# Kernel tuning notes

Hardware: AMD Instinct MI355X
Metric: run time of the kernel (lower is better)

The kernel has to match this reference:

```python
"""Hybrid autoregressive decoder trunk: 4 post-norm (DeepNorm) layers.

Even layers: multi-head latent attention (MLA, low-rank KV + decoupled rotary key)
and forgetting attention (FoX) run as parallel head groups behind ONE combined input
projection and ONE output projection. Odd layers: sliding-window grouped-query
attention (window 128) with learned per-head attention sinks and rotary q/k.
Every branch carries a SiLU gate path of its own width (Mamba-block style) that
multiplies the branch output before the output projection.
Residual update: x <- LayerNorm(alpha * x + mixer(x)).

Input  x: (BATCH, SEQ, D_MODEL) float32
Output  : (BATCH, SEQ, D_MODEL)
"""
import jax, jax.numpy as jnp
from jax import lax
import numpy as np

D_MODEL = 1024
BATCH = 4
SEQ = 4096
DEPTH = 4

ROPE_THETA = 10000.0
QBLK = 128
MLA_HEADS = 8
MLA_NOPE = 64
MLA_ROPE = 32
MLA_V = 64
MLA_Q_RANK = 256
MLA_KV_RANK = 128
FOX_HEADS = 8
FOX_DIM = 64
SWA_HEADS = 16
SWA_KV_HEADS = 2
SWA_DIM = 64
WINDOW = 128

RMS_EPS = 1e-6
LN_EPS = 1e-5
ALPHA = (2 * DEPTH) ** 0.25
BETA = (8 * DEPTH) ** -0.25

EVEN_WIDTH = MLA_HEADS * MLA_V + FOX_HEADS * FOX_DIM
ODD_WIDTH = SWA_HEADS * SWA_DIM
EVEN_SIZES = (MLA_Q_RANK, MLA_KV_RANK, MLA_ROPE, FOX_HEADS * FOX_DIM,
              FOX_HEADS * FOX_DIM, FOX_HEADS * FOX_DIM, FOX_HEADS, EVEN_WIDTH)
EVEN_IN = sum(EVEN_SIZES)
EVEN_V_START = MLA_Q_RANK + MLA_KV_RANK + MLA_ROPE + 2 * FOX_HEADS * FOX_DIM
ODD_SIZES = (SWA_HEADS * SWA_DIM, SWA_KV_HEADS * SWA_DIM, SWA_KV_HEADS * SWA_DIM, ODD_WIDTH)
ODD_IN = sum(ODD_SIZES)
ODD_V_START = SWA_HEADS * SWA_DIM + SWA_KV_HEADS * SWA_DIM
N_EVEN = (DEPTH + 1) // 2
N_ODD = DEPTH // 2


def _split(h, sizes):
    cuts = [int(c) for c in np.cumsum(sizes)[:-1]]
    return jnp.split(h, cuts, axis=-1)


def _heads(t, n_heads):
    b, s, _ = t.shape
    return t.reshape(b, s, n_heads, -1).transpose(0, 2, 1, 3)


def _merge(t):
    b, h, s, d = t.shape
    return t.transpose(0, 2, 1, 3).reshape(b, s, h * d)


def rms_norm(t, g):
    tf = t.astype(jnp.float32)
    tf = tf * lax.rsqrt(jnp.mean(tf * tf, axis=-1, keepdims=True) + RMS_EPS)
    return (tf * g.astype(jnp.float32)).astype(t.dtype)


def layer_norm(t, g, b):
    tf = t.astype(jnp.float32)
    mu = jnp.mean(tf, axis=-1, keepdims=True)
    var = jnp.mean(jnp.square(tf - mu), axis=-1, keepdims=True)
    y = (tf - mu) * lax.rsqrt(var + LN_EPS) * g.astype(jnp.float32) + b.astype(jnp.float32)
    return y.astype(t.dtype)


def rope(t, pos):
    d = t.shape[-1]
    inv = ROPE_THETA ** (-jnp.arange(0, d, 2, dtype=jnp.float32) / d)
    ang = pos.astype(jnp.float32)[:, None] * inv[None, :]
    cos, sin = jnp.cos(ang), jnp.sin(ang)
    t1, t2 = jnp.split(t.astype(jnp.float32), 2, axis=-1)
    return jnp.concatenate([t1 * cos - t2 * sin, t2 * cos + t1 * sin], axis=-1).astype(t.dtype)


def causal_block_attention(q, k, v, scale, cum_logf=None):
    """Causal softmax attention swept over 128-query blocks.
    q, k: (B, H, S, Dk); v: (B, H, S, Dv); cum_logf: optional (B, H, S) float32
    cumulative log forget gates, adding c[t] - c[s] to logit[t, s]."""
    b, h, s, dk = q.shape
    dv = v.shape[-1]
    nb = s // QBLK
    qb = q.reshape(b, h, nb, QBLK, dk).transpose(2, 0, 1, 3, 4)
    kpos = jnp.arange(s)
    idx = jnp.arange(nb)

    def block(args):
        if cum_logf is None:
            q_i, i = args
        else:
            q_i, c_i, i = args
        sc = jnp.einsum('bhqd,bhkd->bhqk', q_i, k,
                        preferred_element_type=jnp.float32) * scale
        if cum_logf is not None:
            sc = sc + c_i[..., :, None] - cum_logf[..., None, :]
        qpos = i * QBLK + jnp.arange(QBLK)
        mask = kpos[None, :] <= qpos[:, None]
        sc = jnp.where(mask, sc, -jnp.inf)
        p = jax.nn.softmax(sc, axis=-1)
        return jnp.einsum('bhqk,bhkd->bhqd', p.astype(v.dtype), v)

    if cum_logf is None:
        xs = (qb, idx)
    else:
        cb = cum_logf.reshape(b, h, nb, QBLK).transpose(2, 0, 1, 3)
        xs = (qb, cb, idx)
    out = lax.map(block, xs)
    return out.transpose(1, 2, 0, 3, 4).reshape(b, h, s, dv)


def sliding_window_sink_attention(q, k, v, sinks):
    """Banded causal GQA: position t attends s with 0 <= t - s < WINDOW, plus a
    learned per-head sink logit in the softmax denominator.
    q: (B, H, S, D); k, v: (B, Hkv, S, D); sinks: (H,)"""
    b, h, s, d = q.shape
    hkv = k.shape[1]
    g = h // hkv
    nb = s // QBLK
    scale = d ** -0.5
    qb = q.reshape(b, hkv, g, nb, QBLK, d).transpose(3, 0, 1, 2, 4, 5)
    pad = ((0, 0), (0, 0), (QBLK, 0), (0, 0))
    kp = jnp.pad(k, pad)
    vp = jnp.pad(v, pad)
    sink = sinks.astype(jnp.float32).reshape(1, hkv, g, 1, 1)

    def block(args):
        q_i, i = args
        start = i * QBLK
        k_i = lax.dynamic_slice_in_dim(kp, start, 2 * QBLK, axis=2)
        v_i = lax.dynamic_slice_in_dim(vp, start, 2 * QBLK, axis=2)
        sc = jnp.einsum('bkgqd,bkjd->bkgqj', q_i, k_i,
                        preferred_element_type=jnp.float32) * scale
        qpos = start + jnp.arange(QBLK)
        kpos = start - QBLK + jnp.arange(2 * QBLK)
        diff = qpos[:, None] - kpos[None, :]
        mask = (diff >= 0) & (diff < WINDOW) & (kpos[None, :] >= 0)
        sc = jnp.where(mask, sc, -jnp.inf)
        logits = jnp.concatenate(
            [sc, jnp.broadcast_to(sink, sc.shape[:-1] + (1,))], axis=-1)
        p = jax.nn.softmax(logits, axis=-1)[..., :-1]
        return jnp.einsum('bkgqj,bkjd->bkgqd', p.astype(v.dtype), v_i)

    out = lax.map(block, (qb, jnp.arange(nb)))
    return out.transpose(1, 2, 3, 0, 4, 5).reshape(b, h, s, d)


def even_mixer(x, w_in, q_norm, w_uq, kv_norm, w_ukv, b_f, w_out, pos):
    b, s, _ = x.shape
    h = x @ w_in
    cq, ckv, k_pe, fq, fk, fv, f_logit, gate = _split(h, EVEN_SIZES)
    q = (rms_norm(cq, q_norm) @ w_uq).reshape(b, s, MLA_HEADS, MLA_NOPE + MLA_ROPE)
    q = q.transpose(0, 2, 1, 3)
    q_nope, q_pe = q[..., :MLA_NOPE], rope(q[..., MLA_NOPE:], pos)
    kv = (rms_norm(ckv, kv_norm) @ w_ukv).reshape(b, s, MLA_HEADS, MLA_NOPE + MLA_V)
    kv = kv.transpose(0, 2, 1, 3)
    k_nope, v_mla = kv[..., :MLA_NOPE], kv[..., MLA_NOPE:]
    k_pe = rope(k_pe[:, None], pos)
    q_mla = jnp.concatenate([q_nope, q_pe], axis=-1)
    k_mla = jnp.concatenate(
        [k_nope, jnp.broadcast_to(k_pe, (b, MLA_HEADS, s, MLA_ROPE))], axis=-1)
    o_mla = causal_block_attention(q_mla, k_mla, v_mla, (MLA_NOPE + MLA_ROPE) ** -0.5)
    log_f = jax.nn.log_sigmoid((f_logit + b_f).astype(jnp.float32))
    cum = lax.cumsum(log_f, axis=1).transpose(0, 2, 1)
    o_fox = causal_block_attention(_heads(fq, FOX_HEADS), _heads(fk, FOX_HEADS),
                                   _heads(fv, FOX_HEADS), FOX_DIM ** -0.5, cum)
    o = jnp.concatenate([_merge(o_mla), _merge(o_fox)], axis=-1)
    return (o * jax.nn.silu(gate)) @ w_out


def odd_mixer(x, w_in, sinks, w_out, pos):
    h = x @ w_in
    q, k, v, gate = _split(h, ODD_SIZES)
    q = rope(_heads(q, SWA_HEADS), pos)
    k = rope(_heads(k, SWA_KV_HEADS), pos)
    v = _heads(v, SWA_KV_HEADS)
    o = _merge(sliding_window_sink_attention(q, k, v, sinks))
    return (o * jax.nn.silu(gate)) @ w_out


def setup_inputs(seed: int = 0) -> dict:
    key = jax.random.key(seed)
    ks = jax.random.split(key, 16)
    nrm = jax.random.normal
    even_in_scale = jnp.ones((EVEN_IN,), jnp.float32).at[
        EVEN_V_START:EVEN_V_START + FOX_HEADS * FOX_DIM].set(BETA)
    ukv_scale = jnp.tile(jnp.concatenate([jnp.ones((MLA_NOPE,), jnp.float32),
                                          jnp.full((MLA_V,), BETA, jnp.float32)]), MLA_HEADS)
    odd_in_scale = jnp.ones((ODD_IN,), jnp.float32).at[
        ODD_V_START:ODD_V_START + SWA_KV_HEADS * SWA_DIM].set(BETA)
    return {
        "x": nrm(ks[0], (BATCH, SEQ, D_MODEL), jnp.float32),
        "even_w_in": nrm(ks[1], (N_EVEN, D_MODEL, EVEN_IN), jnp.float32) * D_MODEL ** -0.5 * even_in_scale,
        "even_q_norm": 1.0 + 0.02 * nrm(ks[2], (N_EVEN, MLA_Q_RANK), jnp.float32),
        "even_w_uq": nrm(ks[3], (N_EVEN, MLA_Q_RANK, MLA_HEADS * (MLA_NOPE + MLA_ROPE)), jnp.float32) * MLA_Q_RANK ** -0.5,
        "even_kv_norm": 1.0 + 0.02 * nrm(ks[4], (N_EVEN, MLA_KV_RANK), jnp.float32),
        "even_w_ukv": nrm(ks[5], (N_EVEN, MLA_KV_RANK, MLA_HEADS * (MLA_NOPE + MLA_V)), jnp.float32) * MLA_KV_RANK ** -0.5 * ukv_scale,
        "even_b_f": jax.random.uniform(ks[6], (N_EVEN, FOX_HEADS), jnp.float32, 1.0, 6.0),
        "even_w_out": nrm(ks[7], (N_EVEN, EVEN_WIDTH, D_MODEL), jnp.float32) * EVEN_WIDTH ** -0.5 * BETA,
        "even_ln_g": 1.0 + 0.02 * nrm(ks[8], (N_EVEN, D_MODEL), jnp.float32),
        "even_ln_b": 0.02 * nrm(ks[9], (N_EVEN, D_MODEL), jnp.float32),
        "odd_w_in": nrm(ks[10], (N_ODD, D_MODEL, ODD_IN), jnp.float32) * D_MODEL ** -0.5 * odd_in_scale,
        "odd_sinks": 0.5 * nrm(ks[11], (N_ODD, SWA_HEADS), jnp.float32),
        "odd_w_out": nrm(ks[12], (N_ODD, ODD_WIDTH, D_MODEL), jnp.float32) * ODD_WIDTH ** -0.5 * BETA,
        "odd_ln_g": 1.0 + 0.02 * nrm(ks[13], (N_ODD, D_MODEL), jnp.float32),
        "odd_ln_b": 0.02 * nrm(ks[14], (N_ODD, D_MODEL), jnp.float32),
    }


def reference(x, even_w_in, even_q_norm, even_w_uq, even_kv_norm, even_w_ukv, even_b_f,
              even_w_out, even_ln_g, even_ln_b, odd_w_in, odd_sinks, odd_w_out,
              odd_ln_g, odd_ln_b):
    pos = jnp.arange(x.shape[1])
    for layer in range(DEPTH):
        j = layer // 2
        if layer % 2 == 0:
            y = even_mixer(x, even_w_in[j], even_q_norm[j], even_w_uq[j], even_kv_norm[j],
                           even_w_ukv[j], even_b_f[j], even_w_out[j], pos)
            x = layer_norm(ALPHA * x + y, even_ln_g[j], even_ln_b[j])
        else:
            y = odd_mixer(x, odd_w_in[j], odd_sinks[j], odd_w_out[j], pos)
            x = layer_norm(ALPHA * x + y, odd_ln_g[j], odd_ln_b[j])
    return x
```

## Files before the change

kernel.hip:

```cpp
#include <hip/hip_runtime.h>
#include <cstdio>
#include <cstdint>

#ifndef MK_N_LAUNCHES
#define MK_N_LAUNCHES 19
#endif

#define LAS __attribute__((address_space(3)))
typedef unsigned short bf16_t;
typedef short bf16x8 __attribute__((ext_vector_type(8)));
typedef short s16x4 __attribute__((ext_vector_type(4)));
typedef float f32x4 __attribute__((ext_vector_type(4)));
typedef float f32x2 __attribute__((ext_vector_type(2)));
typedef float f32x16 __attribute__((ext_vector_type(16)));
typedef unsigned u32x4 __attribute__((ext_vector_type(4)));
typedef unsigned u32x2 __attribute__((ext_vector_type(2)));

constexpr int NWAVES = 8;
constexpr int MTOK = 16384, DMODEL = 1024, SEQ = 4096, NBATCH = 4, DEPTH = 4;
constexpr int EVEN_IN = 2984, EVEN_INP = 3072, ODD_IN = 2304;
constexpr float RMS_EPS = 1e-6f, LN_EPS = 1e-5f;
constexpr float ALPHA = 1.6817928305074290f;
constexpr float LOG2E = 1.4426950408889634f;
constexpr float SC_MLA = 0.10206207261596575f * LOG2E;
constexpr float SC_64 = 0.125f * LOG2E;

constexpr size_t MiB = 1u << 20;
constexpr size_t WS_CTL = 0, CTL_ZERO_BYTES = 1 * MiB;
constexpr size_t WS_TABS = 1 * MiB;
constexpr size_t WS_TABM = 2 * MiB;
constexpr size_t WS_LOGF = 2 * MiB + 512 * 1024;
constexpr size_t WS_CUM = 3 * MiB;
constexpr size_t WS_SSQ = 3 * MiB + 512 * 1024;
constexpr size_t WS_W = 4 * MiB;
constexpr size_t W_INE = 0, W_UP = 6 * MiB, W_OUTE = 7 * MiB, W_INO = 9 * MiB, W_OUTO = 14 * MiB, W_LAYER = 16 * MiB;
constexpr size_t WS_XB = 36 * MiB;
constexpr size_t WS_G = 68 * MiB;
constexpr size_t WS_HA = 100 * MiB;
constexpr size_t WS_QM = 116 * MiB;
constexpr size_t WS_KM = 140 * MiB;
constexpr size_t WS_VM = 164 * MiB;
constexpr size_t WS_FQ = 180 * MiB, WS_FK = 196 * MiB, WS_FV = 212 * MiB;
constexpr size_t WS_QS = 116 * MiB;
constexpr size_t WS_KS = 148 * MiB, WS_VS = 152 * MiB;
constexpr size_t WS_END = 228 * MiB;

constexpr int RING_BYTES = 131072;
constexpr int LDS_BYTES = 147456;

__device__ __forceinline__ unsigned cvt_pk_bf16(float lo, float hi) { unsigned r; asm volatile("v_cvt_pk_bf16_f32 %0, %1, %2" : "=v"(r) : "v"(lo), "v"(hi)); return r; }
__device__ __forceinline__ float bf_lo(unsigned w) { return __uint_as_float(w << 16); }
__device__ __forceinline__ float bf_hi(unsigned w) { return __uint_as_float(w & 0xffff0000u); }
__device__ __forceinline__ u32x4 pack8(f32x4 a, f32x4 b) { u32x4 w; w.x = cvt_pk_bf16(a[0], a[1]); w.y = cvt_pk_bf16(a[2], a[3]); w.z = cvt_pk_bf16(b[0], b[1]); w.w = cvt_pk_bf16(b[2], b[3]); return w; }
__device__ __forceinline__ float silu_f(float g) { return g * __builtin_amdgcn_rcpf(1.0f + __expf(-g)); }
__device__ __forceinline__ float logsigmoid_f(float v) { return fminf(v, 0.f) - log1pf(__expf(-fabsf(v))); }
__device__ __forceinline__ float shx(float v, int mask, int lane) { return __int_as_float(__builtin_amdgcn_ds_bpermute((lane ^ mask) << 2, __float_as_int(v))); }
__device__ __forceinline__ float swap32_max(float v) { auto rr = __builtin_amdgcn_permlane32_swap(__float_as_uint(v), __float_as_uint(v), false, false); return fmaxf(__uint_as_float(rr[0]), __uint_as_float(rr[1])); }
__device__ __forceinline__ float swap32_add(float v) { auto rr = __builtin_amdgcn_permlane32_swap(__float_as_uint(v), __float_as_uint(v), false, false); return __uint_as_float(rr[0]) + __uint_as_float(rr[1]); }
#define LDS_WAIT() asm volatile("s_waitcnt lgkmcnt(0)" ::: "memory")
#define VM_WAIT() asm volatile("s_waitcnt vmcnt(0)" ::: "memory")
__device__ __forceinline__ void rope8(f32x4& v0, f32x4& v1, const f32x4 c0, const f32x4 c1) {
    const float a0 = v0[0], b0 = v0[1], a1 = v0[2], b1 = v0[3], a2 = v1[0], b2 = v1[1], a3 = v1[2], b3 = v1[3];
    v0[0] = a0 * c0[0] - b0 * c0[1]; v0[1] = b0 * c0[0] + a0 * c0[1];
    v0[2] = a1 * c0[2] - b1 * c0[3]; v0[3] = b1 * c0[2] + a1 * c0[3];
    v1[0] = a2 * c1[0] - b2 * c1[1]; v1[1] = b2 * c1[0] + a2 * c1[1];
    v1[2] = a3 * c1[2] - b3 * c1[3]; v1[3] = b3 * c1[2] + a3 * c1[3];
}

namespace pg8 {
constexpr int BM = 256, BK = 64, HALF = 128, HTB = HALF * BK * 2, STAGE_BYTES = 8 * HTB, NXCD = 8, WGM = 8;
__host__ __device__ __forceinline__ int lds_byte(int r, int c) { const int st = (r >> 4) * 2 + (c >> 5), rr = r & 15, cc = c & 31, ob = rr * 64 + cc * 2; return st * 1024 + (ob ^ (((ob >> 9) & 1) << 5)); }
__host__ __device__ __forceinline__ void stage_rc(int b, int& R, int& C) { const int st = b / 1024, sb = b % 1024, swz = sb ^ (((sb >> 9) & 1) << 5); R = (st >> 1) * 16 + swz / 64; C = (st & 1) * 32 + (swz % 64) / 2; }
__host__ __device__ __forceinline__ int perm32(int rho) { const int n = rho >> 4, i = rho & 15; return 8 * (i >> 2) + 4 * n + (i & 3); }

struct Unit { int pm, pn; };
struct Gemm { const bf16_t* A; const bf16_t* Bt; int M, N, K, lda, split_pn, split_off; };

struct StaticOrder {
    int nM, nN, nwg, G, c;
    __host__ __device__ void init(int M, int N, int G_, int c_) { nM = M / BM; nN = N / BM; nwg = nM * nN; G = G_; c = c_; }
    __host__ __device__ bool next(int i, Unit& u) const {
        const long L = (long)i * G + c; if (L >= nwg) return false;
        int wgid = (int)L; { const int q = nwg / NXCD, r = nwg % NXCD, xcd = wgid % NXCD, off = wgid / NXCD; wgid = (xcd < r ? xcd * (q + 1) : r * (q + 1) + (xcd - r) * q) + off; }
        const int nig = WGM * nN, gid = wgid / nig, fm = gid * WGM, gsz = (nM - fm) < WGM ? (nM - fm) : WGM;
        u.pm = fm + ((wgid % nig) % gsz); u.pn = (wgid % nig) / gsz; return true;
    }
};

template <class Epi, bool ALIGN_EPI>
__device__ __forceinline__ void gemm_phase(LAS unsigned char* lds, const Gemm g, const StaticOrder& S, const Epi& E) {
    int tid_ = threadIdx.x; asm volatile("" : "+v"(tid_));
    const int tid = tid_, wid = __builtin_amdgcn_readfirstlane(tid >> 6), lane = tid & 63, wr = wid >> 2, wc = wid & 3, fr = lane & 15, fq = lane >> 4;
    const int K = g.K, nt = K / BK, lda = g.lda;
    unsigned voffA[2], voffB[2];
#pragma unroll
    for (int i = 0; i < 2; ++i) { int R, C; stage_rc(tid * 16 + i * 8192, R, C); const int Rb = Epi::PERM ? ((R & ~31) + perm32(R & 31)) : R;
        voffA[i] = (unsigned)(R * lda + C) * 2u; voffB[i] = (unsigned)(Rb * K + C) * 2u; }
    const size_t kstep = (size_t)(BK * 2);
    const size_t hstepA = (size_t)HALF * lda * 2, hstepB = (size_t)HALF * K * 2;
    const size_t tstepA = 2 * hstepA, tstepB = 2 * hstepB;
    const unsigned ldsw = (unsigned)wid * 1024u;
    const int aoff = lds_byte(wr * 64 + fr, fq * 8), boff = lds_byte(wc * 32 + fr, fq * 8);
#define PG8_SA(b, h) (((b) * 2 + (h)) * HTB)
#define PG8_SB(b, h) ((4 + (b) * 2 + (h)) * HTB)
#define PG8_STAGE(bufoff, gbase, voff) do { _Pragma("unroll") for (int _i = 0; _i < 2; ++_i) \
        __builtin_amdgcn_global_load_lds((const unsigned*)((const char*)(gbase) + (voff)[_i]), (LAS unsigned*)(lds + (bufoff) + ldsw + _i * 8192), 16, 0, 0); } while (0)
#define PG8_LDA(dst, b, h) do { _Pragma("unroll") for (int m = 0; m < 4; ++m) _Pragma("unroll") for (int k = 0; k < 2; ++k) dst[m][k] = *(const LAS bf16x8*)(lds + PG8_SA(b, h) + aoff + m * 2048 + k * 1024); } while (0)
#define PG8_LDB(dst, b, h) do { _Pragma("unroll") for (int n = 0; n < 2; ++n) _Pragma("unroll") for (int k = 0; k < 2; ++k) dst[n][k] = *(const LAS bf16x8*)(lds + PG8_SB(b, h) + boff + n * 2048 + k * 1024); } while (0)
#define PG8_MMA(ai, bj, At, Bt) do { __builtin_amdgcn_s_setprio(1); _Pragma("unroll") for (int m = 0; m < 4; ++m) _Pragma("unroll") for (int n = 0; n < 2; ++n) _Pragma("unroll") for (int k = 0; k < 2; ++k) \
        acc[ai][bj][m][n] = __builtin_amdgcn_mfma_f32_16x16x32_bf16(Bt[n][k], At[m][k], acc[ai][bj][m][n], 0, 0, 0); __builtin_amdgcn_s_setprio(0); } while (0)
#define PG8_WAIT_V(n) asm volatile("s_waitcnt vmcnt(" #n ")" ::: "memory")
#define PG8_WAIT_L(n) asm volatile("s_waitcnt lgkmcnt(" #n ")" ::: "memory")
#define PG8_BAR __builtin_amdgcn_s_barrier()
#define PG8_SCHED __builtin_amdgcn_sched_barrier(0)
#define PG8_APTR(u) ((const char*)g.A + (size_t)(u).pm * tstepA + ((u).pn >= g.split_pn ? (size_t)g.split_off * 2 : (size_t)0))
    Unit cur, nxt; int ui = 0;
    if (!S.next(0, cur)) return;
    f32x4 acc[2][2][4][2];
#pragma unroll
    for (int a = 0; a < 2; ++a)
#pragma unroll
        for (int b = 0; b < 2; ++b)
#pragma unroll
            for (int m = 0; m < 4; ++m)
#pragma unroll
                for (int n = 0; n < 2; ++n) acc[a][b][m][n] = (f32x4){0.f, 0.f, 0.f, 0.f};
    bf16x8 At[4][2], B0[2][2], B1[2][2];
    const char* cA = PG8_APTR(cur); const char* cB = (const char*)g.Bt + (size_t)cur.pn * tstepB;
    PG8_STAGE(PG8_SB(0, 0), cB, voffB); PG8_STAGE(PG8_SB(0, 1), cB + hstepB, voffB); PG8_STAGE(PG8_SA(0, 0), cA, voffA); PG8_STAGE(PG8_SA(0, 1), cA + hstepA, voffA);
    if (wr == 1) PG8_BAR;
    PG8_WAIT_V(2); PG8_BAR;
    PG8_STAGE(PG8_SB(1, 0), cB + kstep, voffB); PG8_STAGE(PG8_SA(1, 0), cA + kstep, voffA); PG8_STAGE(PG8_SB(1, 1), cB + hstepB + kstep, voffB);
    PG8_WAIT_V(6); PG8_BAR;
    for (;;) {
        const bool has_next = S.next(ui + 1, nxt);
        const char* nA = has_next ? PG8_APTR(nxt) : cA; const char* nB = has_next ? (const char*)g.Bt + (size_t)nxt.pn * tstepB : cB;
#pragma nounroll
        for (int t = 0; t < nt; t += 2) {
            const bool last = (t == nt - 2);
            const char* a1 = cA + (size_t)(t + 1) * kstep;
            const char* a2 = last ? nA : cA + (size_t)(t + 2) * kstep; const char* b2 = last ? nB : cB + (size_t)(t + 2) * kstep;
            const char* a3 = a2 + kstep; const char* b3 = b2 + kstep;
            PG8_LDB(B0, 0, 0); PG8_LDB(B1, 0, 1); PG8_SCHED; PG8_LDA(At, 0, 0); PG8_STAGE(PG8_SA(1, 1), a1 + hstepA, voffA);
            PG8_WAIT_V(8); PG8_WAIT_L(0); PG8_BAR; PG8_MMA(0, 0, At, B0); PG8_MMA(0, 1, At, B1); PG8_BAR; PG8_SCHED;
            PG8_LDA(At, 0, 1); PG8_STAGE(PG8_SB(0, 0), b2, voffB); PG8_STAGE(PG8_SB(0, 1), b2 + hstepB, voffB); PG8_STAGE(PG8_SA(0, 0), a2, voffA);
            PG8_WAIT_V(8); PG8_WAIT_L(0); PG8_BAR; PG8_MMA(1, 0, At, B0); PG8_MMA(1, 1, At, B1); PG8_BAR; PG8_SCHED;
            PG8_LDB(B0, 1, 0); PG8_LDB(B1, 1, 1); PG8_SCHED; PG8_LDA(At, 1, 0); PG8_STAGE(PG8_SA(0, 1), a2 + hstepA, voffA);
            PG8_WAIT_V(8); PG8_WAIT_L(0); PG8_BAR; PG8_MMA(0, 0, At, B0); PG8_MMA(0, 1, At, B1); PG8_BAR; PG8_SCHED;
            PG8_LDA(At, 1, 1); PG8_STAGE(PG8_SB(1, 0), b3, voffB); PG8_STAGE(PG8_SB(1, 1), b3 + hstepB, voffB); PG8_STAGE(PG8_SA(1, 0), a3, voffA);
            PG8_WAIT_V(8); PG8_WAIT_L(0); PG8_BAR; PG8_MMA(1, 0, At, B0); PG8_MMA(1, 1, At, B1); PG8_BAR; PG8_SCHED;
        }
        if constexpr (ALIGN_EPI) { if (wr == 0) PG8_BAR; }
        if constexpr (!Epi::AFTER_DRAIN) { E(acc, cur, wr, wc, fr, fq); }
        if (!has_next) break;
#pragma unroll
        for (int a = 0; a < 2; ++a)
#pragma unroll
            for (int b = 0; b < 2; ++b)
// ... 122 lines not shown
                    if (pn < 4) { const f32x4* cs = (const f32x4*)(tabS + ((size_t)pos * 32 + ((lc & 63) >> 1)) * 2); rope8(v0, v1, cs[0], cs[1]);
                        v0 = v0 * SC_64; v1 = v1 * SC_64; *(u32x4*)(QS + (size_t)row * 1024 + pn * 256 + lc) = pack8(v0, v1); }
                    else if (pn == 4) {
                        if (bj == 0) { const f32x4* cs = (const f32x4*)(tabS + ((size_t)pos * 32 + ((lc & 63) >> 1)) * 2); rope8(v0, v1, cs[0], cs[1]); *(u32x4*)(KS + (size_t)row * 128 + lc) = pack8(v0, v1); }
                        else *(u32x4*)(VS + (size_t)row * 128 + (lc - HALF)) = pack8(v0, v1); }
                    else {
#pragma unroll
                        for (int e = 0; e < 4; ++e) { v0[e] = silu_f(v0[e]); v1[e] = silu_f(v1[e]); }
                        *(u32x4*)(G + (size_t)row * 1024 + (pn - 5) * 256 + lc) = pack8(v0, v1); } }
                asm volatile("" ::: "memory");
            }
    }
};

struct EpiResid {
    static constexpr bool PERM = false, AFTER_DRAIN = false;
    const float* base; float* out;
    __device__ __forceinline__ void operator()(AccT acc, const Unit& u, int wr, int wc, int fr, int fq) const {
#pragma unroll
        for (int ai = 0; ai < 2; ++ai)
#pragma unroll
            for (int m = 0; m < 4; ++m) { const size_t off = (size_t)(u.pm * BM + ai * HALF + wr * 64 + m * 16 + fr) * DMODEL + u.pn * BM + wc * 32 + 4 * fq;
#pragma unroll
                for (int bj = 0; bj < 2; ++bj)
#pragma unroll
                    for (int n = 0; n < 2; ++n) { const f32x4 bs = *(const f32x4*)(base + off + bj * HALF + n * 16); *(f32x4*)(out + off + bj * HALF + n * 16) = bs * ALPHA + acc[ai][bj][m][n]; } }
    }
};
}

namespace att {
constexpr int KBUF = 12288, VBUF = 8192, BBUF = 256, BUFSZ = KBUF + VBUF + BBUF;
constexpr int OFF_WS = 2 * BUFSZ, OFF_OST = OFF_WS + NWAVES * 256, LDS_TOTAL = OFF_OST + NWAVES * 4096;
static_assert(LDS_TOTAL <= RING_BYTES, "attention LDS");
__device__ __forceinline__ int crow(int r, int hi) { return (r & 3) + 8 * (r >> 2) + 4 * hi; }
__device__ __forceinline__ s16x4 vtr(const LAS unsigned char* p) { typedef short v4i16_t __attribute__((ext_vector_type(4))); return __builtin_bit_cast(s16x4, __builtin_amdgcn_ds_read_tr16_b64_v4i16((LAS v4i16_t*)p)); }

template <int DK, int MODE>
__device__ __forceinline__ void attn_unit(LAS unsigned char* lds, const bf16_t* Qb, int ldq, const bf16_t* Kb, int ldk, const bf16_t* Vb, int ldv, bf16_t* Gb, int ldg,
                                          const float* cum, float sink2, int q0) {
    int tid_ = threadIdx.x; asm volatile("" : "+v"(tid_));
    const int tid = tid_, lane = tid & 63, wid = __builtin_amdgcn_readfirstlane(tid >> 6), r32 = lane & 31, hi = lane >> 5;
    const int qw = q0 + 32 * wid;
    bf16x8 qr[DK / 16];
#pragma unroll
    for (int d0 = 0; d0 < DK / 16; ++d0) qr[d0] = *(const bf16x8*)(Qb + (size_t)(qw + r32) * ldq + d0 * 16 + hi * 8);
    float ct2 = 0.f; if (MODE == 1) ct2 = cum[qw + r32];
    const int kbeg = (MODE == 2) ? (q0 >= 128 ? q0 - 128 : 0) : 0, kend = q0 + 256, nt = (kend - kbeg) >> 6;
    LAS float* wsf = (LAS float*)(lds + OFF_WS) + wid * 64;
    u32x4 kst0, kst1 = (u32x4){0u, 0u, 0u, 0u}, vst; float bst = 0.f;
#define ATT_ISSUE(k0_) do { const int k0i = (k0_); \
        kst0 = *(const u32x4*)(Kb + (size_t)(k0i + lane) * ldk + wid * 8); \
        if (DK == 96 && wid < 4) kst1 = *(const u32x4*)(Kb + (size_t)(k0i + lane) * ldk + (8 + wid) * 8); \
        vst = *(const u32x4*)(Vb + (size_t)(k0i + (tid >> 3)) * ldv + ((tid >> 2) & 1) * 32 + (tid & 3) * 8); \
        if (MODE == 1 && tid < 64) bst = cum[k0i + tid]; } while (0)
#define ATT_COMMIT(bo_) do { const int boi = (bo_); \
        *(LAS u32x4*)(lds + boi + wid * 1024 + lane * 16) = kst0; \
        if (DK == 96 && wid < 4) *(LAS u32x4*)(lds + boi + (8 + wid) * 1024 + lane * 16) = kst1; \
        *(LAS u32x4*)(lds + boi + KBUF + ((tid >> 2) & 1) * 4096 + (tid >> 3) * 64 + (tid & 3) * 16) = vst; \
        if (MODE == 1 && tid < 64) *(LAS float*)(lds + boi + KBUF + VBUF + tid * 4) = bst; } while (0)
    float mhat = -64.f, lsum = 0.f; f32x16 o0 = f32x16{}, o1 = f32x16{};
    ATT_ISSUE(kbeg); ATT_COMMIT(0); __syncthreads();
    const int vaddr = ((lane >> 4) & 1) * 32 + (lane & 3) * 8 + (4 * hi + ((lane & 15) >> 2)) * 64;
    for (int t = 0; t < nt; ++t) {
        const int cur = (t & 1) * BUFSZ, k0 = kbeg + 64 * t;
        if (t + 1 < nt) ATT_ISSUE(k0 + 64);
        const bool need = (MODE == 2) ? (k0 + 63 >= qw - 127 && k0 <= qw + 31) : (k0 <= qw + 31);
        if (need) {
            f32x16 p0, p1; const float ci = ct2 - mhat;
#pragma unroll
            for (int r = 0; r < 16; ++r) { p0[r] = ci; p1[r] = ci; }
#pragma unroll
            for (int d0 = 0; d0 < DK / 16; ++d0) {
                const bf16x8 b0 = *(const LAS bf16x8*)(lds + cur + (2 * d0 + hi) * 1024 + r32 * 16);
                const bf16x8 b1 = *(const LAS bf16x8*)(lds + cur + (2 * d0 + hi) * 1024 + 512 + r32 * 16);
                p0 = __builtin_amdgcn_mfma_f32_32x32x16_bf16(b0, qr[d0], p0, 0, 0, 0);
                p1 = __builtin_amdgcn_mfma_f32_32x32x16_bf16(b1, qr[d0], p1, 0, 0, 0);
            }
            if (MODE == 1) {
#pragma unroll
                for (int g = 0; g < 4; ++g) { const f32x4 c0 = *(const LAS f32x4*)(lds + cur + KBUF + VBUF + (8 * g + 4 * hi) * 4), c1 = *(const LAS f32x4*)(lds + cur + KBUF + VBUF + (32 + 8 * g + 4 * hi) * 4);
#pragma unroll
                    for (int e = 0; e < 4; ++e) { p0[4 * g + e] -= c0[e]; p1[4 * g + e] -= c1[e]; } }
            }
            if (MODE == 2 || k0 + 63 > qw) {
                const int q = qw + r32;
#pragma unroll
                for (int r = 0; r < 16; ++r) { const int kv = k0 + crow(r, hi);
                    const bool bad0 = (kv > q) || (MODE == 2 && q - kv >= 128), bad1 = (kv + 32 > q) || (MODE == 2 && q - (kv + 32) >= 128);
                    p0[r] = bad0 ? -INFINITY : p0[r]; p1[r] = bad1 ? -INFINITY : p1[r]; }
            }
            float rm = fmaxf(p0[0], p1[0]);
#pragma unroll
            for (int r = 1; r < 16; ++r) rm = fmaxf(rm, fmaxf(p0[r], p1[r]));
            rm = swap32_max(rm);
            if (__any(rm > 8.0f)) {
                const float dl = fmaxf(rm, 0.f); mhat += dl;
#pragma unroll
                for (int r = 0; r < 16; ++r) { p0[r] -= dl; p1[r] -= dl; }
                const float f = __builtin_amdgcn_exp2f(-dl); lsum *= f;
                if (hi == 0) wsf[r32] = f;
                LDS_WAIT();
#pragma unroll
                for (int g = 0; g < 4; ++g) { const f32x4 fv = *(const LAS f32x4*)(wsf + 8 * g + 4 * hi);
#pragma unroll
                    for (int e = 0; e < 4; ++e) { o0[4 * g + e] *= fv[e]; o1[4 * g + e] *= fv[e]; } }
            }
            float sacc = 0.f;
#pragma unroll
            for (int r = 0; r < 16; ++r) { p0[r] = __builtin_amdgcn_exp2f(p0[r]); p1[r] = __builtin_amdgcn_exp2f(p1[r]); sacc += p0[r] + p1[r]; }
            lsum += sacc;
            u32x4 pw[4];
#pragma unroll
            for (int e = 0; e < 4; ++e) { pw[0][e] = cvt_pk_bf16(p0[2 * e], p0[2 * e + 1]); pw[1][e] = cvt_pk_bf16(p0[8 + 2 * e], p0[8 + 2 * e + 1]);
                                          pw[2][e] = cvt_pk_bf16(p1[2 * e], p1[2 * e + 1]); pw[3][e] = cvt_pk_bf16(p1[8 + 2 * e], p1[8 + 2 * e + 1]); }
            const LAS unsigned char* vb = lds + cur + KBUF + vaddr;
#pragma unroll
            for (int s = 0; s < 4; ++s) {
                const s16x4 l0 = vtr(vb + s * 1024), h0 = vtr(vb + s * 1024 + 512), l1 = vtr(vb + 4096 + s * 1024), h1 = vtr(vb + 4096 + s * 1024 + 512);
                const bf16x8 vf0 = (bf16x8){l0[0], l0[1], l0[2], l0[3], h0[0], h0[1], h0[2], h0[3]}, vf1 = (bf16x8){l1[0], l1[1], l1[2], l1[3], h1[0], h1[1], h1[2], h1[3]};
                const bf16x8 pa = __builtin_bit_cast(bf16x8, pw[s]);
                o0 = __builtin_amdgcn_mfma_f32_32x32x16_bf16(pa, vf0, o0, 0, 0, 0);
                o1 = __builtin_amdgcn_mfma_f32_32x32x16_bf16(pa, vf1, o1, 0, 0, 0);
            }
        }
        if (t + 1 < nt) ATT_COMMIT(cur == 0 ? BUFSZ : 0);
        __syncthreads();
    }
    lsum = swap32_add(lsum);
    if (MODE == 2) lsum += __builtin_amdgcn_exp2f(sink2 - mhat);
    if (hi == 0) wsf[32 + r32] = lsum;
    LDS_WAIT();
    LAS bf16_t* stg = (LAS bf16_t*)(lds + OFF_OST) + wid * 2048;
#pragma unroll
    for (int g = 0; g < 4; ++g) { const f32x4 lv = *(const LAS f32x4*)(wsf + 32 + 8 * g + 4 * hi);
#pragma unroll
        for (int e = 0; e < 4; ++e) { const float rl = 1.0f / lv[e]; const int orow = 8 * g + 4 * hi + e;
            stg[orow * 64 + r32] = (bf16_t)(cvt_pk_bf16(o0[4 * g + e] * rl, 0.f) & 0xffffu); stg[orow * 64 + 32 + r32] = (bf16_t)(cvt_pk_bf16(o1[4 * g + e] * rl, 0.f) & 0xffffu); } }
    LDS_WAIT();
#pragma unroll
    for (int i = 0; i < 4; ++i) { const int row = i * 8 + (lane >> 3), ch = lane & 7;
        const u32x4 ov = *(const LAS u32x4*)(stg + row * 64 + ch * 8);
        bf16_t* gp = Gb + (size_t)(qw + row) * ldg + ch * 8; const u32x4 gv = *(const u32x4*)gp; u32x4 w;
#pragma unroll
        for (int e = 0; e < 4; ++e) w[e] = cvt_pk_bf16(bf_lo(ov[e]) * bf_lo(gv[e]), bf_hi(ov[e]) * bf_hi(gv[e]));
        *(u32x4*)gp = w; }
    LDS_WAIT();
    __syncthreads();
#undef ATT_ISSUE
#undef ATT_COMMIT
}
}

struct Args { const float* in[15]; float* out; unsigned char* ws; int ph_lo, ph_hi; };

struct Frame {
    LAS unsigned char* lds; int tid, lane, wave, vcu, G; unsigned char* ws;
};

__device__ __forceinline__ float wave_sum(float v, int lane) {
#pragma unroll
    for (int o = 1; o < 64; o <<= 1) v += shx(v, o, lane);
    return v;
}

__device__ __forceinline__ int srccol(int kind, int n) {
    if (kind == 1) {
        if (n < 384) return n;
        if (n < 416) { const int p = n - 384; return 384 + (p >> 1) + 16 * (p & 1); }
        if (n < 424) return 1952 + (n - 416);
        if (n < 512) return -1;
        if (n < 2048) return 416 + (n - 512);
        return 1960 + (n - 2048);
    }
    if (kind == 2) { const int h = n / 96, p = n % 96; if (p < 64) return n; const int pp = p - 64; return h * 96 + 64 + (pp >> 1) + 16 * (pp & 1); }
    if (kind == 3) { if (n < 1152) { const int h = n >> 6, p = n & 63; return (h << 6) + (p >> 1) + 32 * (p & 1); } return n; }
    return n;
}
__device__ __forceinline__ void transpose_item(const float* W, int ldw, int Ksrc, const float* gain, bf16_t* WT, int Kdst, int kind, int k0, int n0, LAS float* scr, int lane) {
    const int nl = lane & 31, src = srccol(kind, n0 + nl);
#pragma unroll 8
    for (int i = 0; i < 32; ++i) { const int kk = 2 * i + (lane >> 5), k = k0 + kk; float v = 0.f;
        if (src >= 0 && k < Ksrc) { v = W[(size_t)k * ldw + src]; if (gain) v *= gain[k]; }
        scr[kk * 33 + nl] = v; }
    LDS_WAIT(); asm volatile("" ::: "memory");
    const int c = lane & 7;
#pragma unroll
    for (int j = 0; j < 4; ++j) { const int n = (lane >> 3) + 8 * j; const LAS float* s = scr + (8 * c) * 33 + n;
        u32x4 o; o.x = cvt_pk_bf16(s[0 * 33], s[1 * 33]); o.y = cvt_pk_bf16(s[2 * 33], s[3 * 33]); o.z = cvt_pk_bf16(s[4 * 33], s[5 * 33]); o.w = cvt_pk_bf16(s[6 * 33], s[7 * 33]);
        *(u32x4*)(WT + (size_t)(n0 + n) * Kdst + k0 + 8 * c) = o; }
    LDS_WAIT(); asm volatile("" ::: "memory");
}

__device__ __forceinline__ void p0_prologue(Frame& F, const Args& a) {
    LAS float* scr = (LAS float*)(F.lds + F.wave * 16384);
    const int gw = F.vcu * NWAVES + F.wave, NGW = F.G * NWAVES;
    constexpr int IA = 16 * 96, IB = 4 * 24, IC = 4 * 32, ID = 16 * 32, IE = 16 * 72, IF_ = 16 * 32, IL = IA + IB + IC + ID + IE + IF_;
    for (int it = gw; it < 2 * IL; it += NGW) {
        const int j = it / IL; int r = it % IL; unsigned char* wl = F.ws + WS_W + (size_t)j * W_LAYER;
        if (r < IA) { transpose_item(a.in[1] + (size_t)j * DMODEL * EVEN_IN, EVEN_IN, DMODEL, nullptr, (bf16_t*)(wl + W_INE), DMODEL, 1, 64 * (r / 96), 32 * (r % 96), scr, F.lane); continue; } r -= IA;
        if (r < IB) { transpose_item(a.in[3] + (size_t)j * 256 * 768, 768, 256, a.in[2] + j * 256, (bf16_t*)(wl + W_UP), 256, 2, 64 * (r / 24), 32 * (r % 24), scr, F.lane); continue; } r -= IB;
        if (r < IC) { transpose_item(a.in[5] + (size_t)j * 128 * 1024, 1024, 128, a.in[4] + j * 128, (bf16_t*)(wl + W_UP) + 768 * 256, 256, 0, 64 * (r / 32), 32 * (r % 32), scr, F.lane); continue; } r -= IC;
        if (r < ID) { transpose_item(a.in[7] + (size_t)j * DMODEL * DMODEL, DMODEL, DMODEL, nullptr, (bf16_t*)(wl + W_OUTE), DMODEL, 0, 64 * (r / 32), 32 * (r % 32), scr, F.lane); continue; } r -= ID;
        if (r < IE) { transpose_item(a.in[10] + (size_t)j * DMODEL * ODD_IN, ODD_IN, DMODEL, nullptr, (bf16_t*)(wl + W_INO), DMODEL, 3, 64 * (r / 72), 32 * (r % 72), scr, F.lane); continue; } r -= IE;
        transpose_item(a.in[12] + (size_t)j * DMODEL * DMODEL, DMODEL, DMODEL, nullptr, (bf16_t*)(wl + W_OUTO), DMODEL, 0, 64 * (r / 32), 32 * (r % 32), scr, F.lane);
    }
    bf16_t* XB = (bf16_t*)(F.ws + WS_XB);
    for (int m = gw; m < MTOK; m += NGW) { const f32x4* xr = (const f32x4*)(a.in[0] + (size_t)m * DMODEL) + F.lane; u32x2* o8 = (u32x2*)(XB + (size_t)m * DMODEL) + F.lane;
#pragma unroll
        for (int j = 0; j < 4; ++j) { const f32x4 v = xr[64 * j]; u32x2 w; w.x = cvt_pk_bf16(v[0], v[1]); w.y = cvt_pk_bf16(v[2], v[3]); o8[64 * j] = w; } }
    float* tabS = (float*)(F.ws + WS_TABS); float* tabM = (float*)(F.ws + WS_TABM);
    const int gt = (F.vcu * NWAVES + F.wave) * 64 + F.lane, NT = F.G * NWAVES * 64;
    for (int idx = gt; idx < SEQ * 32 + SEQ * 16; idx += NT) {
        if (idx < SEQ * 32) { const int pos = idx >> 5, i = idx & 31; const float inv = powf(10000.0f, -(float)(2 * i) / 64.0f); const float ang = (float)pos * inv; tabS[2 * idx] = cosf(ang); tabS[2 * idx + 1] = sinf(ang); }
        else { const int jx = idx - SEQ * 32; const int pos = jx >> 4, i = jx & 15; const float inv = powf(10000.0f, -(float)(2 * i) / 32.0f); const float ang = (float)pos * inv; tabM[2 * jx] = cosf(ang); tabM[2 * jx + 1] = sinf(ang); }
    }
}

__device__ __forceinline__ void scan_seq(const float* src, float* dst, int lane) {
    asm volatile("" : "+v"(lane));
    float carry = 0.f;
    for (int j = 0; j < SEQ / 256; ++j) {
        f32x4 v = *(const f32x4*)(src + j * 256 + lane * 4);
        v[1] += v[0]; v[2] += v[1]; v[3] += v[2];
        const float tot = v[3]; float inc = tot;
#pragma unroll
        for (int o = 1; o < 64; o <<= 1) { const float t = __int_as_float(__builtin_amdgcn_ds_bpermute((lane - o) << 2, __float_as_int(inc))); if (lane >= o) inc += t; }
        const float ex = inc - tot + carry;
        f32x4 w; w[0] = (v[0] + ex) * LOG2E; w[1] = (v[1] + ex) * LOG2E; w[2] = (v[2] + ex) * LOG2E; w[3] = (v[3] + ex) * LOG2E;
        *(f32x4*)(dst + j * 256 + lane * 4) = w;
        carry += __int_as_float(__builtin_amdgcn_readlane(__float_as_int(inc), 63));
    }
}

__device__ __forceinline__ void ln_rows(Frame& F, float* z, const float* g, const float* b, bf16_t* XB) {
    const int gw = F.vcu * NWAVES + F.wave, NGW = F.G * NWAVES;
    int lane_ = F.lane; asm volatile("" : "+v"(lane_));
    f32x4 gv[4], bv[4];
#pragma unroll
    for (int j = 0; j < 4; ++j) { gv[j] = ((const f32x4*)g)[lane_ + 64 * j]; bv[j] = ((const f32x4*)b)[lane_ + 64 * j]; }
    for (int m = gw; m < MTOK; m += NGW) {
        f32x4* xr = (f32x4*)(z + (size_t)m * DMODEL) + lane_; f32x4 v[4]; float s = 0.f;
#pragma unroll
        for (int j = 0; j < 4; ++j) { v[j] = xr[64 * j]; s += (v[j][0] + v[j][1]) + (v[j][2] + v[j][3]); }
        const float mean = wave_sum(s, lane_) * (1.f / DMODEL); float s2 = 0.f;
#pragma unroll
        for (int j = 0; j < 4; ++j) { v[j] = v[j] - mean; s2 += (v[j][0] * v[j][0] + v[j][1] * v[j][1]) + (v[j][2] * v[j][2] + v[j][3] * v[j][3]); }
        const float rstd = 1.f / sqrtf(wave_sum(s2, lane_) * (1.f / DMODEL) + LN_EPS);
        u32x2* o8 = (u32x2*)(XB + (size_t)m * DMODEL) + lane_;
#pragma unroll
        for (int j = 0; j < 4; ++j) { const f32x4 y = v[j] * rstd * gv[j] + bv[j]; xr[64 * j] = y; u32x2 w; w.x = cvt_pk_bf16(y[0], y[1]); w.y = cvt_pk_bf16(y[2], y[3]); o8[64 * j] = w; }
    }
}

constexpr int N_PHASES = 19;
__global__ void __launch_bounds__(NWAVES * 64, 2) fwd(Args args) {
    extern __shared__ __attribute__((aligned(16))) unsigned char lds_raw[];
    Frame F;
    F.lds = (LAS unsigned char*)lds_raw; F.tid = threadIdx.x; F.lane = F.tid & 63; F.wave = __builtin_amdgcn_readfirstlane(F.tid >> 6);
    F.G = gridDim.x; { const int bx = blockIdx.x; F.vcu = (F.G % 8 == 0) ? (bx % 8) * (F.G / 8) + bx / 8 : bx; }
    F.ws = args.ws;
    unsigned char* ws = args.ws;
    const int lo = args.ph_lo, hi = args.ph_hi;
#ifndef PHM
#define PHM 0xFFFF
#endif
#define RUN(k) (lo <= (k) && (k) < hi)
#define SEAM(k) do { if (RUN(k) && RUN((k) + 1)) {   } } while (0)
    bf16_t* XB = (bf16_t*)(ws + WS_XB); bf16_t* G = (bf16_t*)(ws + WS_G);
    float* tabS = (float*)(ws + WS_TABS); float* tabM = (float*)(ws + WS_TABM);

    if ((PHM & 1) && RUN(0)) { p0_prologue(F, args); }
    SEAM(0);
    for (int L = 0; L < DEPTH; ++L) {
        const int j = L >> 1, pb = 1 + 9 * (L >> 1) + 5 * (L & 1);
        unsigned char* wl = ws + WS_W + (size_t)j * W_LAYER;
        const float* xbase = (L == 0) ? args.in[0] : args.out;
        if ((L & 1) == 0) {
            if ((PHM & 2) && RUN(pb)) {
                pg8::Gemm g{XB, (const bf16_t*)(wl + W_INE), MTOK, EVEN_INP, DMODEL, DMODEL, 1 << 30, 0}; pg8::StaticOrder S; S.init(MTOK, EVEN_INP, F.G, (int)blockIdx.x);
                pg8::EpiEvenIn E{(bf16_t*)(ws + WS_HA), (bf16_t*)(ws + WS_KM), (bf16_t*)(ws + WS_FQ), (bf16_t*)(ws + WS_FK), (bf16_t*)(ws + WS_FV), G, (float*)(ws + WS_SSQ), (float*)(ws + WS_LOGF), args.in[6] + j * 8, tabM};
                pg8::gemm_phase<pg8::EpiEvenIn, true>(F.lds, g, S, E);
            }
            SEAM(pb);
            if ((PHM & 4) && RUN(pb + 1)) {
                if (F.wave == 0) for (int sq = F.G - 1 - (int)blockIdx.x; sq < NBATCH * 8; sq += F.G) scan_seq((const float*)(ws + WS_LOGF) + (size_t)sq * SEQ, (float*)(ws + WS_CUM) + (size_t)sq * SEQ, F.lane);
                pg8::Gemm g{(const bf16_t*)(ws + WS_HA), (const bf16_t*)(wl + W_UP), MTOK, 1792, 256, 512, 3, 256}; pg8::StaticOrder S; S.init(MTOK, 1792, F.G, (int)blockIdx.x);
                pg8::EpiUp E{(bf16_t*)(ws + WS_QM), (bf16_t*)(ws + WS_KM), (bf16_t*)(ws + WS_VM), (const float*)(ws + WS_SSQ), tabM};
                pg8::gemm_phase<pg8::EpiUp, true>(F.lds, g, S, E);
            }
            SEAM(pb + 1);
            if ((PHM & 8) && RUN(pb + 2)) {
                for (int jj = F.vcu; jj < 1024; jj += F.G) {
                    const int i = jj >> 8, c = jj & 255, bh = c >> 3, s = c & 7, b = bh >> 3, h = bh & 7, qb = (i & 1) ? 15 - s : s;
                    const size_t r0 = (size_t)b * SEQ;
                    if (i < 2) att::attn_unit<96, 0>(F.lds, (const bf16_t*)(ws + WS_QM) + r0 * 768 + h * 96, 768, (const bf16_t*)(ws + WS_KM) + r0 * 768 + h * 96, 768,
                                                     (const bf16_t*)(ws + WS_VM) + r0 * 512 + h * 64, 512, G + r0 * 1024 + h * 64, 1024, nullptr, 0.f, qb * 256);
                    else att::attn_unit<64, 1>(F.lds, (const bf16_t*)(ws + WS_FQ) + r0 * 512 + h * 64, 512, (const bf16_t*)(ws + WS_FK) + r0 * 512 + h * 64, 512,
                                               (const bf16_t*)(ws + WS_FV) + r0 * 512 + h * 64, 512, G + r0 * 1024 + 512 + h * 64, 1024, (const float*)(ws + WS_CUM) + (size_t)bh * SEQ, 0.f, qb * 256);
                }
            }
            SEAM(pb + 2);
            if ((PHM & 16) && RUN(pb + 3)) {
                pg8::Gemm g{G, (const bf16_t*)(wl + W_OUTE), MTOK, DMODEL, DMODEL, DMODEL, 1 << 30, 0}; pg8::StaticOrder S; S.init(MTOK, DMODEL, F.G, (int)blockIdx.x);
                pg8::EpiResid E{xbase, args.out};
                pg8::gemm_phase<pg8::EpiResid, true>(F.lds, g, S, E);
            }
            SEAM(pb + 3);
            if ((PHM & 32) && RUN(pb + 4)) ln_rows(F, args.out, args.in[8] + j * DMODEL, args.in[9] + j * DMODEL, XB);
            SEAM(pb + 4);
        } else {
            if ((PHM & 64) && RUN(pb)) {
                pg8::Gemm g{XB, (const bf16_t*)(wl + W_INO), MTOK, ODD_IN, DMODEL, DMODEL, 1 << 30, 0}; pg8::StaticOrder S; S.init(MTOK, ODD_IN, F.G, (int)blockIdx.x);
                pg8::EpiOddIn E{(bf16_t*)(ws + WS_QS), (bf16_t*)(ws + WS_KS), (bf16_t*)(ws + WS_VS), G, tabS};
                pg8::gemm_phase<pg8::EpiOddIn, true>(F.lds, g, S, E);
            }
            SEAM(pb);
            if ((PHM & 128) && RUN(pb + 1)) {
                for (int jj = F.vcu; jj < 1024; jj += F.G) {
                    const int hq = jj & 7, qb = (jj >> 3) & 15, hk = (jj >> 7) & 1, b = jj >> 8, h = hk * 8 + hq;
                    const size_t r0 = (size_t)b * SEQ;
                    att::attn_unit<64, 2>(F.lds, (const bf16_t*)(ws + WS_QS) + r0 * 1024 + h * 64, 1024, (const bf16_t*)(ws + WS_KS) + r0 * 128 + hk * 64, 128,
                                          (const bf16_t*)(ws + WS_VS) + r0 * 128 + hk * 64, 128, G + r0 * 1024 + h * 64, 1024, nullptr, args.in[11][j * 16 + h] * LOG2E, qb * 256);
                }
            }
            SEAM(pb + 1);
            if ((PHM & 256) && RUN(pb + 2)) {
                pg8::Gemm g{G, (const bf16_t*)(wl + W_OUTO), MTOK, DMODEL, DMODEL, DMODEL, 1 << 30, 0}; pg8::StaticOrder S; S.init(MTOK, DMODEL, F.G, (int)blockIdx.x);
                pg8::EpiResid E{xbase, args.out};
                pg8::gemm_phase<pg8::EpiResid, true>(F.lds, g, S, E);
            }
            SEAM(pb + 2);
            if ((PHM & 512) && RUN(pb + 3)) ln_rows(F, args.out, args.in[13] + j * DMODEL, args.in[14] + j * DMODEL, XB);
            SEAM(pb + 3);
        }
    }
#undef RUN
#undef SEAM
}

extern "C" void kernel_launch(void* const* d_in, const int* in_sizes, int n_in, void* d_out, int out_size, void* d_ws, size_t ws_size, hipStream_t stream) {
    static int grid = 0;
    if (grid == 0) {
        if (n_in != 15 || in_sizes[0] != MTOK * DMODEL || out_size != MTOK * DMODEL || ws_size < WS_END) { fprintf(stderr, "kernel_launch: unexpected shapes (n_in %d, in0 %d, out %d, ws %zu)\n", n_in, n_in > 0 ? in_sizes[0] : -1, out_size, ws_size); grid = -1; return; }
        int dev = 0, cus = 0;
        if (hipGetDevice(&dev) != hipSuccess || hipDeviceGetAttribute(&cus, hipDeviceAttributeMultiprocessorCount, dev) != hipSuccess) { grid = -1; return; }
        if (hipFuncSetAttribute((const void*)fwd, hipFuncAttributeMaxDynamicSharedMemorySize, LDS_BYTES) != hipSuccess) { fprintf(stderr, "kernel_launch: hipFuncSetAttribute failed\n"); grid = -1; return; }
        grid = cus;
    }
    if (grid < 0) return;
    Args a{};
    for (int i = 0; i < 15; ++i) a.in[i] = (const float*)d_in[i];
    a.out = (float*)d_out; a.ws = (unsigned char*)d_ws;
    if (MK_N_LAUNCHES == 1) { a.ph_lo = 0; a.ph_hi = N_PHASES; hipLaunchKernelGGL(fwd, dim3(grid), dim3(NWAVES * 64), LDS_BYTES, stream, a); }
    else for (int p = 0; p < N_PHASES; ++p) { a.ph_lo = p; a.ph_hi = p + 1; hipLaunchKernelGGL(fwd, dim3(grid), dim3(NWAVES * 64), LDS_BYTES, stream, a); }
}
```

Baseline: 1.593 ms.

## Fuse all phases into one cooperative persistent launch with XCD-hierarchical grid barrier

Replaces the 19 separate per-phase kernel launches with a single cooperative launch. Phases are separated by a two-level grid barrier: blocks first synchronise within their XCD using atomic counters, then one block per XCD synchronises across XCDs. Control words are zeroed with a memset before the launch. This removes launch gaps and tail drain between phases. In exchange it adds spin-wait cost, relies on cooperative residency of the whole grid, and carries a timeout fallback that could break out of a barrier and hide a deadlock.

```diff
diff --git a/kernel.hip b/kernel.hip
--- a/kernel.hip
+++ b/kernel.hip
@@ -3,7 +3,7 @@
 #include <cstdint>
 
 #ifndef MK_N_LAUNCHES
-#define MK_N_LAUNCHES 19
+#define MK_N_LAUNCHES 1
 #endif
 
 #define LAS __attribute__((address_space(3)))
@@ -432,6 +432,67 @@
 }
 }
 
+#define XB_TMO      128
+#define XB_XCNT(j)  (256  + 64 * (j))
+#define XB_XSUB(j)  (1280 + 64 * (j))
+#define XB_XGEN(j)  (2304 + 64 * (j))
+#define XB_TOP      3328
+#define XB_TOPGEN   3392
+#define XCD_BAR_WORDS 3456
+#define XB_SPIN_CAP (1u << 18)
+__device__ __forceinline__ unsigned xb_ld(unsigned* p)              { return __hip_atomic_load(p, __ATOMIC_RELAXED, __HIP_MEMORY_SCOPE_AGENT); }
+__device__ __forceinline__ unsigned xb_add(unsigned* p, unsigned v) { return __hip_atomic_fetch_add(p, v, __ATOMIC_RELAXED, __HIP_MEMORY_SCOPE_AGENT); }
+__device__ __forceinline__ unsigned xb_xcc_id() { return (unsigned)__builtin_amdgcn_s_getreg((3 << 11) | 20) & 0xFu; }
+#define XB_SPIN(cond, bar) do { unsigned _sp = 0; while (cond) { __builtin_amdgcn_s_sleep(1); \
+    if ((++_sp & 255u) == 0u) { if (xb_ld(&(bar)[XB_TMO])) break; if (_sp > XB_SPIN_CAP) { atomicAdd(&(bar)[XB_TMO], 1u); break; } } } } while (0)
+struct XcdBarrier { unsigned* bar; unsigned x; volatile LAS unsigned* st; };
+__device__ __forceinline__ XcdBarrier xcd_barrier_post(unsigned* bar, volatile LAS unsigned* st) {
+    XcdBarrier b; b.bar = bar; b.x = xb_xcc_id(); b.st = st;
+    if (threadIdx.x == 0) (void)xb_add(&bar[XB_XCNT(b.x)], 1u);
+    return b;
+}
+__device__ __forceinline__ void xcd_barrier_complete(unsigned* bar, unsigned x, unsigned& nloc, unsigned& nx) {
+    const unsigned G = gridDim.x * gridDim.y * gridDim.z;
+    unsigned sum, cnt, mine, sp = 0u;
+    for (;;) {
+        sum = 0u; cnt = 0u; mine = 0u;
+#pragma unroll
+        for (unsigned j = 0; j < 16; ++j) { const unsigned c = xb_ld(&bar[XB_XCNT(j)]); sum += c; cnt += (c > 0u) ? 1u : 0u; mine = (j == x) ? c : mine; }
+        if (sum == G) break;
+        __builtin_amdgcn_s_sleep(1);
+        if ((++sp & 255u) == 0u) { if (xb_ld(&bar[XB_TMO])) break; if (sp > XB_SPIN_CAP) { atomicAdd(&bar[XB_TMO], 1u); break; } }
+    }
+    nloc = mine > 0u ? mine : 1u; nx = cnt > 0u ? cnt : 1u;
+}
+__device__ __forceinline__ void xcd_barrier(const XcdBarrier& b) {
+    asm volatile("s_waitcnt vmcnt(0)" ::: "memory");
+    __syncthreads();
+    if (threadIdx.x == 0) {
+        unsigned* bar = b.bar;
+        __builtin_amdgcn_s_waitcnt(0);
+        unsigned nloc = b.st[0], nx = b.st[1];
+        if (nloc == 0u) { xcd_barrier_complete(bar, b.x, nloc, nx); b.st[0] = nloc; b.st[1] = nx; }
+        const unsigned old = xb_add(&bar[XB_XSUB(b.x)], 1u);
+        const unsigned gen = old / nloc;
+        if (old + 1u == (gen + 1u) * nloc) {
+            __builtin_amdgcn_fence(__ATOMIC_RELEASE, "agent");
+            asm volatile("s_waitcnt vmcnt(0)" ::: "memory");
+            const unsigned og = xb_add(&bar[XB_TOP], 1u);
+            const unsigned tg = og / nx;
+            if (og + 1u == (tg + 1u) * nx) xb_add(&bar[XB_TOPGEN], 1u);
+            else XB_SPIN(xb_ld(&bar[XB_TOPGEN]) == tg, bar);
+            __builtin_amdgcn_fence(__ATOMIC_ACQUIRE, "agent");
+            xb_add(&bar[XB_XGEN(b.x)], 1u);
+            asm volatile("s_waitcnt vmcnt(0)" ::: "memory");
+        } else {
+            XB_SPIN(xb_ld(&bar[XB_XGEN(b.x)]) == gen, bar);
+            __builtin_amdgcn_fence(__ATOMIC_ACQUIRE, "agent");
+            asm volatile("s_waitcnt vmcnt(0)" ::: "memory");
+        }
+    }
+    __syncthreads();
+}
+
 struct Args { const float* in[15]; float* out; unsigned char* ws; int ph_lo, ph_hi; };
 
 struct Frame {
@@ -542,11 +603,16 @@
     F.ws = args.ws;
     unsigned char* ws = args.ws;
     const int lo = args.ph_lo, hi = args.ph_hi;
+    volatile LAS unsigned* bst = (volatile LAS unsigned*)(F.lds + RING_BYTES + 64);
+    if (F.tid < 2) bst[F.tid] = 0u;
+    __syncthreads();
+    XcdBarrier gbar; gbar.bar = (unsigned*)(ws + WS_CTL) + 4096; gbar.x = 0; gbar.st = bst;
+    if (hi - lo > 1) gbar = xcd_barrier_post((unsigned*)(ws + WS_CTL) + 4096, bst);
 #ifndef PHM
 #define PHM 0xFFFF
 #endif
 #define RUN(k) (lo <= (k) && (k) < hi)
-#define SEAM(k) do { if (RUN(k) && RUN((k) + 1)) {   } } while (0)
+#define SEAM(k) do { if (RUN(k) && RUN((k) + 1)) { xcd_barrier(gbar); } } while (0)
     bf16_t* XB = (bf16_t*)(ws + WS_XB); bf16_t* G = (bf16_t*)(ws + WS_G);
     float* tabS = (float*)(ws + WS_TABS); float* tabM = (float*)(ws + WS_TABM);
 
@@ -632,6 +698,11 @@
     Args a{};
     for (int i = 0; i < 15; ++i) a.in[i] = (const float*)d_in[i];
     a.out = (float*)d_out; a.ws = (unsigned char*)d_ws;
-    if (MK_N_LAUNCHES == 1) { a.ph_lo = 0; a.ph_hi = N_PHASES; hipLaunchKernelGGL(fwd, dim3(grid), dim3(NWAVES * 64), LDS_BYTES, stream, a); }
+    if (MK_N_LAUNCHES == 1) {
+        if (hipMemsetAsync((char*)d_ws + WS_CTL, 0, CTL_ZERO_BYTES, stream) != hipSuccess) { fprintf(stderr, "kernel_launch: memset of the control words failed\n"); return; }
+        a.ph_lo = 0; a.ph_hi = N_PHASES; void* kargs[] = {&a};
+        const hipError_t e = hipLaunchCooperativeKernel((const void*)fwd, dim3(grid), dim3(NWAVES * 64), kargs, LDS_BYTES, stream);
+        if (e != hipSuccess) fprintf(stderr, "kernel_launch: cooperative launch failed: %s (grid %d)\n", hipGetErrorString(e), grid);
+    }
     else for (int p = 0; p < N_PHASES; ++p) { a.ph_lo = p; a.ph_hi = p + 1; hipLaunchKernelGGL(fwd, dim3(grid), dim3(NWAVES * 64), LDS_BYTES, stream, a); }
 }
```

New measurement: 1.585 ms. Within noise of the previous version (-0.5%).
